# Kernel optimization log

Hardware: AMD Instinct MI355X
Metric: run time of the kernel (lower is better)

## Reference

```python
"""Hybrid decoder trunk: DEPTH layers, each = [parallel S5 state-space + forgetting-attention mixer, merged by per-channel sigmoid gates] followed by a SwiGLU FFN. Every sub-layer uses sandwich RMSNorm and adaLN shift/scale/gate from a per-sequence conditioning vector.

Inputs:  x (BATCH, SEQ, D_MODEL) float32, c (BATCH, D_MODEL) float32, per-layer parameters stacked on a leading DEPTH axis.
Output:  (BATCH, SEQ, D_MODEL).
"""
import math
import jax, jax.numpy as jnp
from jax import lax
import numpy as np

D_MODEL = 1024
BATCH = 8
SEQ = 4096
DEPTH = 2

SSM_GROUP_CH = 16
SSM_GROUPS = D_MODEL // 32
SSM_WIDTH = SSM_GROUPS * SSM_GROUP_CH
SSM_STATE = 64
DT_MIN = 1e-3
DT_MAX = 1e-1
EIG_CLIP = 1e-4
HEAD_DIM = 64
ATTN_HEADS = D_MODEL // 128
ATTN_WIDTH = ATTN_HEADS * HEAD_DIM
Q_BLOCK = 128
N_IN = SSM_WIDTH + 3 * ATTN_WIDTH + ATTN_HEADS + 2 * D_MODEL
D_FF = ((8 * D_MODEL + 3 * 256 - 1) // (3 * 256)) * 256
N_MOD = 6
RMS_EPS = 1e-6


def rmsnorm(x, g):
    xf = x.astype(jnp.float32)
    r = lax.rsqrt(jnp.mean(xf * xf, axis=-1, keepdims=True) + RMS_EPS)
    return (xf * r * g.astype(jnp.float32)).astype(x.dtype)


def _linear_recurrence(e1, e2):
    a1, b1 = e1
    a2, b2 = e2
    return a1 * a2, a2 * b1 + b2


def s5_branch(u, lam_re, lam_im, log_dt, b_re, b_im, c_re, c_im, d_skip, w_glu, b_glu):
    """u: (B, S, SSM_WIDTH) -> (B, S, SSM_WIDTH). Per group g: x_t = Lbar x_{t-1} + Bbar u_t, y_t = Re(C x_t) + D u_t, then GLU."""
    dtype = u.dtype
    bsz, s, _ = u.shape
    f32 = jnp.float32
    uf = u.astype(f32).reshape(bsz, s, SSM_GROUPS, SSM_GROUP_CH)
    lam = lax.complex(jnp.minimum(lam_re.astype(f32), -EIG_CLIP), lam_im.astype(f32))
    dt = jnp.exp(log_dt.astype(f32))[:, None]
    lam_bar = jnp.exp(lam * dt)
    b = lax.complex(b_re.astype(f32), b_im.astype(f32))
    b_bar = ((lam_bar - 1.0) / lam)[..., None] * b
    bu = jnp.einsum('bsgh,gph->bsgp', uf, b_bar)
    a = jnp.broadcast_to(lam_bar, bu.shape)
    _, states = lax.associative_scan(_linear_recurrence, (a, bu), axis=1)
    cm = lax.complex(c_re.astype(f32), c_im.astype(f32))
    y = jnp.real(jnp.einsum('bsgp,ghp->bsgh', states, cm))
    y = y + d_skip.astype(f32).reshape(SSM_GROUPS, SSM_GROUP_CH) * uf
    y = y.reshape(bsz, s, SSM_WIDTH).astype(dtype)
    z = jax.nn.gelu(y)
    return z * jax.nn.sigmoid(z @ w_glu + b_glu)


def forgetting_attention(q, k, v, f_logit, b_f):
    """q,k,v: (B,S,ATTN_WIDTH); f_logit: (B,S,H). logit[t,s] = q_t.k_s/sqrt(d) + sum_{s<j<=t} log f_j, causal."""
    bsz, s, _ = q.shape
    nb = s // Q_BLOCK
    f32 = jnp.float32
    q = q.reshape(bsz, s, ATTN_HEADS, HEAD_DIM).transpose(0, 2, 1, 3)
    k = k.reshape(bsz, s, ATTN_HEADS, HEAD_DIM).transpose(0, 2, 1, 3)
    v = v.reshape(bsz, s, ATTN_HEADS, HEAD_DIM).transpose(0, 2, 1, 3)
    log_f = jax.nn.log_sigmoid(f_logit.astype(f32) + b_f.astype(f32))
    cum = jnp.cumsum(log_f, axis=1).transpose(0, 2, 1)
    q_blocks = q.reshape(bsz, ATTN_HEADS, nb, Q_BLOCK, HEAD_DIM).transpose(2, 0, 1, 3, 4)
    cum_blocks = cum.reshape(bsz, ATTN_HEADS, nb, Q_BLOCK).transpose(2, 0, 1, 3)
    k_pos = jnp.arange(s)
    scale = HEAD_DIM ** -0.5

    def one_block(args):
        qb, cb, i = args
        logits = jnp.einsum('bhqd,bhkd->bhqk', qb, k).astype(f32) * scale
        logits = logits + cb[..., None] - cum[:, :, None, :]
        q_pos = i * Q_BLOCK + jnp.arange(Q_BLOCK)
        logits = jnp.where(k_pos[None, :] <= q_pos[:, None], logits, -jnp.inf)
        p = jax.nn.softmax(logits, axis=-1).astype(v.dtype)
        return jnp.einsum('bhqk,bhkd->bhqd', p, v)

    out = lax.map(one_block, (q_blocks, cum_blocks, jnp.arange(nb)))
    return out.transpose(1, 0, 3, 2, 4).reshape(bsz, s, ATTN_WIDTH)


def setup_inputs(seed: int = 0) -> dict:
    key = jax.random.key(seed)
    ks = jax.random.split(key, 32)
    f32 = jnp.float32
    nrm = lambda k, shape, s: jax.random.normal(k, shape, f32) * s
    L, D, G, P, H = DEPTH, D_MODEL, SSM_GROUPS, SSM_STATE, SSM_GROUP_CH
    lam_im0 = jnp.pi * jnp.arange(P, dtype=f32)
    return {
        "x": nrm(ks[0], (BATCH, SEQ, D), 1.0),
        "c": nrm(ks[1], (BATCH, D), 1.0),
        "w_ada": nrm(ks[2], (L, D, N_MOD * D), 0.5 * D ** -0.5),
        "b_ada": nrm(ks[3], (L, N_MOD * D), 0.02),
        "g_pre_mix": 1.0 + nrm(ks[4], (L, D), 0.02),
        "g_post_mix": 1.0 + nrm(ks[5], (L, D), 0.02),
        "g_pre_ffn": 1.0 + nrm(ks[6], (L, D), 0.02),
        "g_post_ffn": 1.0 + nrm(ks[7], (L, D), 0.02),
        "w_in": nrm(ks[8], (L, D, N_IN), D ** -0.5),
        "lam_re": -0.5 + nrm(ks[9], (L, G, P), 0.01),
        "lam_im": lam_im0 + nrm(ks[10], (L, G, P), 0.01),
        "log_dt": jax.random.uniform(ks[11], (L, G), f32, math.log(DT_MIN), math.log(DT_MAX)),
        "b_re": nrm(ks[12], (L, G, P, H), (2 * H) ** -0.5),
        "b_im": nrm(ks[13], (L, G, P, H), (2 * H) ** -0.5),
        "c_re": nrm(ks[14], (L, G, H, P), (2 * P) ** -0.5),
        "c_im": nrm(ks[15], (L, G, H, P), (2 * P) ** -0.5),
        "d_skip": nrm(ks[16], (L, SSM_WIDTH), 1.0),
        "w_glu": nrm(ks[17], (L, SSM_WIDTH, SSM_WIDTH), SSM_WIDTH ** -0.5),
        "b_glu": nrm(ks[18], (L, SSM_WIDTH), 0.02),
        "b_f": jax.random.uniform(ks[19], (L, ATTN_HEADS), f32, 1.0, 5.0),
        "w_pa": nrm(ks[20], (L, SSM_WIDTH, D), SSM_WIDTH ** -0.5),
        "w_pb": nrm(ks[21], (L, ATTN_WIDTH, D), ATTN_WIDTH ** -0.5),
        "w_o": nrm(ks[22], (L, D, D), D ** -0.5),
        "w_ffn_gate": nrm(ks[23], (L, D, D_FF), D ** -0.5),
        "w_ffn_up": nrm(ks[24], (L, D, D_FF), D ** -0.5),
        "w_ffn_down": nrm(ks[25], (L, D_FF, D), D_FF ** -0.5),
    }


def reference(x, c, w_ada, b_ada, g_pre_mix, g_post_mix, g_pre_ffn, g_post_ffn, w_in,
              lam_re, lam_im, log_dt, b_re, b_im, c_re, c_im, d_skip, w_glu, b_glu, b_f,
              w_pa, w_pb, w_o, w_ffn_gate, w_ffn_up, w_ffn_down):
    split_at = np.cumsum([SSM_WIDTH, ATTN_WIDTH, ATTN_WIDTH, ATTN_WIDTH, ATTN_HEADS, D_MODEL]).tolist()
    cond = jax.nn.silu(c)
    for l in range(DEPTH):
        mod = cond @ w_ada[l] + b_ada[l]
        shift_m, scale_m, gate_m, shift_f, scale_f, gate_f = jnp.split(mod[:, None, :], N_MOD, axis=-1)

        h = rmsnorm(x, g_pre_mix[l]) * (1.0 + scale_m) + shift_m
        proj = h @ w_in[l]
        u_ssm, q, k, v, f_logit, g_a, g_b = jnp.split(proj, split_at, axis=-1)
        y_ssm = s5_branch(u_ssm, lam_re[l], lam_im[l], log_dt[l], b_re[l], b_im[l],
                          c_re[l], c_im[l], d_skip[l], w_glu[l], b_glu[l])
        y_att = forgetting_attention(q, k, v, f_logit, b_f[l])
        merged = jax.nn.sigmoid(g_a) * (y_ssm @ w_pa[l]) + jax.nn.sigmoid(g_b) * (y_att @ w_pb[l])
        y = merged @ w_o[l]
        x = x + gate_m * rmsnorm(y, g_post_mix[l])

        h = rmsnorm(x, g_pre_ffn[l]) * (1.0 + scale_f) + shift_f
        y = (jax.nn.silu(h @ w_ffn_gate[l]) * (h @ w_ffn_up[l])) @ w_ffn_down[l]
        x = x + gate_f * rmsnorm(y, g_post_ffn[l])
    return x
```

## Files before the change

### kernel.hip

```cpp
#include <hip/hip_runtime.h>
#include <hip/hip_cooperative_groups.h>
#include <cstdio>
#include <cstdint>
namespace cg = cooperative_groups;
__device__ __forceinline__ int tid_now() { int t = threadIdx.x; asm volatile("" : "+v"(t)); return t; }
namespace pg8 {
#define PG8_LAS __attribute__((address_space(3)))
typedef unsigned short bf16_t;
typedef short bf16x8 __attribute__((ext_vector_type(8)));
typedef float f32x4 __attribute__((ext_vector_type(4)));
typedef unsigned u32x4 __attribute__((ext_vector_type(4)));
constexpr int BM = 256, BK = 64, HALF = 128, HTB = HALF * BK * 2  , STAGE_BYTES = 8 * HTB, NXCD = 8, WGM = 8;

__host__ __device__ __forceinline__ int lds_byte(int r, int c) { const int st = (r >> 4) * 2 + (c >> 5), rr = r & 15, cc = c & 31, ob = rr * 64 + cc * 2; return st * 1024 + (ob ^ (((ob >> 9) & 1) << 5)); }
__host__ __device__ __forceinline__ void stage_rc(int b, int& R, int& C) { const int st = b / 1024, sb = b % 1024, swz = sb ^ (((sb >> 9) & 1) << 5); R = (st >> 1) * 16 + swz / 64; C = (st & 1) * 32 + (swz % 64) / 2; }
__host__ __device__ __forceinline__ int perm32(int rho) { const int n = rho >> 4, i = rho & 15; return 8 * (i >> 2) + 4 * n + (i & 3); }

struct Unit { int pm, pn; };
struct Gemm { const bf16_t* A; const bf16_t* Bt; int K, lda, ldb; };

struct StaticOrder {
    int nM, nN, nwg, G, c;
    __host__ __device__ void init(int M, int N, int G_, int c_) { nM = M / BM; nN = N / BM; nwg = nM * nN; G = G_; c = c_; }
    __host__ __device__ bool next(int i, Unit& u) const {
// ... 398 lines not shown
  const bf16*vsrc=Vh+(long)(16*(wid&3)+(lane>>2))*DM+(wid>>2)*32+(lane&3)*8;
  const unsigned kdst=lds0+LDS_K+wid*1024, vdst=lds0+LDS_V+wid*1024;
  #define DMA_K(t,slot) do{ glds16(ksrc+(long)(t)*KVBLK*DM,(unsigned)__builtin_amdgcn_readfirstlane(kdst+(slot))); glds16(kxsrc+(long)(t)*KVBLK*8,(unsigned)__builtin_amdgcn_readfirstlane(lds0+LDS_K+8192+(slot))); }while(0)
  #define DMA_V(t,slot) glds16(vsrc+(long)(t)*KVBLK*DM,(unsigned)__builtin_amdgcn_readfirstlane(vdst+(slot)))
  const int vb0=(int)(lds0+LDS_V)+((lane>>4)&1)*32+(lane&3)*8+(4*hi+((lane&15)>>2))*64;
  const char*Kbase=shm+LDS_K; bf16x8 kf[8]; s16x4 kx[2];
  const lds_cptr shm3=(lds_cptr)shm; const lds_cptr kp0=shm3+LDS_K+hi*1024+r32*16; const lds_cptr vp0=shm3+LDS_V+((lane>>4)&1)*32+(lane&3)*8+(4*hi+((lane&15)>>2))*64;
  const int NT=(q0+QB)/KVBLK;
  DMA_K(0,0);DMA_V(0,0);DMA_K(1,SLOTB);
  bf16x8 qr[4];
  s16x4 qx; { const uint2 one3=make_uint2(0x3F803F80u,0x00003F80u); qx=__builtin_bit_cast(s16x4,one3); }
  #pragma unroll
  for(int d0=0;d0<4;++d0)qr[d0]=*reinterpret_cast<const bf16x8*>(&Qw[(long)r32*DM+d0*16+hi*8]);
  float l_reg=0.f;f32x16 o[2];o[0]=f32x16{};o[1]=f32x16{};f32x16 negm;
  _Pragma("unroll") for(int r=0;r<16;++r)negm[r]=cqv; asm volatile("":"+v"(negm));
  const int qrel=wid*QBLK+r32;
  #define CMASK(P0,P1,t) do{int jb_=(t)-(NT-4); if(jb_>=0)cmask(P0,P1,jb_,qrel,hi);}while(0)
  bool resc=false;
  #define START(P0,P1) do{ const float rm=rowmax(P0,P1); resc=false; \
    { const float dl=rm; \
      _Pragma("unroll") for(int r=0;r<16;++r){P0[r]=fsub_s(P0[r],dl);P1[r]=fsub_s(P1[r],dl);} \
      _Pragma("unroll") for(int r=0;r<16;++r)negm[r]=fsub_s(negm[r],dl); asm volatile("":"+v"(negm)); } \
    _Pragma("unroll") for(int r=0;r<16;++r)P0[r]=__builtin_amdgcn_exp2f(P0[r]); }while(0)
  #define RESC() do{ if(resc){ asm volatile("s_waitcnt lgkmcnt(0)":::"memory"); \
      _Pragma("unroll") for(int d_=0;d_<2;++d_) _Pragma("unroll") for(int r=0;r<16;++r)o[d_][r]*=wsf[crow(r,hi)]; } }while(0)
  f32x16 pA0,pA1,pB0,pB1;
  int sl_prev=0,sl_cur=0,sl_next=SLOTB;
  #define ROT() do{sl_prev=sl_cur;sl_cur=sl_next;sl_next=(sl_next==(NSLOT-1)*SLOTB)?0:sl_next+SLOTB;}while(0)
  DMA_K(2,2*SLOTB);
  WAIT_BAR(5);
  qkt(pA0,pA1,Kbase,qr,qx,negm,r32,hi);asm volatile("s_nop 15\n\ts_nop 7":"+v"(pA0),"+v"(pA1));CMASK(pA0,pA1,0);
  START(pA0,pA1);
  _Pragma("unroll") for(int r=0;r<16;++r)pA1[r]=__builtin_amdgcn_exp2f(pA1[r]);
  WAIT_BAR(0);
  DMA_K(3,0);DMA_V(1,SLOTB);
  ROT();
  kload8(kf,kp0+sl_cur); kloadx(kx,kp0+sl_cur);
  WAIT_BAR(3);
  s16x4 vlo[8],vhi[8]; u32x4 pw0,pw1,pw2,pw3;
  #define PKW(P,B) cvtpk_s(P[B],P[B+1])
  #define PAF(k) __builtin_bit_cast(bf16x8,pw##k)
  #define VFR(i) (bf16x8){vlo[i][0],vlo[i][1],vlo[i][2],vlo[i][3],vhi[i][0],vhi[i][1],vhi[i][2],vhi[i][3]}
  #define PIN(x) asm volatile("":"+v"(x))
  #define MX3(a,b,c) __builtin_fmaxf(__builtin_fmaxf((a),(b)),(c))
  #define GAPA(MF,A0,A1,A2,A3,W0,W1,PW) do{ MF; sacc+=A0; sacc+=A1; sacc+=A2; sacc+=A3; PIN(sacc); W0; W1; PIN(PW); SBAR(); }while(0)
  #define EX(v) __builtin_amdgcn_exp2f(v)
  #define GAPB(MF,X,B) do{ MF; X[B]=EX(X[B]); X[B+1]=EX(X[B+1]); X[B+2]=EX(X[B+2]); X[B+3]=EX(X[B+3]); PIN(X); SBAR(); }while(0)
  #define VRD(i) do{ vlo[i]=vtr(vp_+(((i)>>2)*4096+((i)&3)*1024)); vhi[i]=vtr(vp_+(((i)>>2)*4096+((i)&3)*1024+512)); }while(0)
  #define KRD(G,j) do{ if(G){ kload2(kf,kp0+sl_next,j); SBAR(); } }while(0)
  #define STEP(C0,C1,P0,P1,t,GK,GV,GL) do{ SBAR(); \
    const lds_cptr vp_=vp0+sl_prev; \
    C0=MFX(kx[0],qx,negm); C1=MFX(kx[1],qx,negm); SBAR(); \
    VRD(0); SBAR(); float sacc=(P0[0]+P0[1]); \
    GAPA(C0=__builtin_amdgcn_mfma_f32_32x32x16_bf16(kf[0],qr[0],C0,0,0,0), P0[2],P0[3],P0[4],P0[5],     pw0[0]=PKW(P0,0), pw0[1]=PKW(P0,2), pw0); \
    VRD(4); SBAR(); GAPA(C1=__builtin_amdgcn_mfma_f32_32x32x16_bf16(kf[1],qr[0],C1,0,0,0), P0[6],P0[7],P0[8],P0[9],     pw0[2]=PKW(P0,4), pw0[3]=PKW(P0,6), pw0); \
    VRD(1); SBAR(); GAPA(C0=__builtin_amdgcn_mfma_f32_32x32x16_bf16(kf[2],qr[1],C0,0,0,0),   P0[10],P0[11],P0[12],P0[13], pw1[0]=PKW(P0,8), pw1[1]=PKW(P0,10), pw1); \
    VRD(5); SBAR(); GAPA(C1=__builtin_amdgcn_mfma_f32_32x32x16_bf16(kf[3],qr[1],C1,0,0,0),   P0[14],P0[15],P1[0],P1[1],   pw1[2]=PKW(P0,12),pw1[3]=PKW(P0,14), pw1); \
    VRD(2); SBAR(); GAPA(C0=__builtin_amdgcn_mfma_f32_32x32x16_bf16(kf[4],qr[2],C0,0,0,0),   P1[2],P1[3],P1[4],P1[5],     pw2[0]=PKW(P1,0), pw2[1]=PKW(P1,2), pw2); \
    VRD(6); SBAR(); GAPA(C1=__builtin_amdgcn_mfma_f32_32x32x16_bf16(kf[5],qr[2],C1,0,0,0),   P1[6],P1[7],P1[8],P1[9],     pw2[2]=PKW(P1,4), pw2[3]=PKW(P1,6), pw2); \
    VRD(3); SBAR(); GAPA(C0=__builtin_amdgcn_mfma_f32_32x32x16_bf16(kf[6],qr[3],C0,0,0,0),   P1[10],P1[11],P1[12],P1[13], pw3[0]=PKW(P1,8), pw3[1]=PKW(P1,10), pw3); \
    VRD(7); SBAR(); GAPA(C1=__builtin_amdgcn_mfma_f32_32x32x16_bf16(kf[7],qr[3],C1,0,0,0),   P1[14],P1[15],0.f,0.f,       pw3[2]=PKW(P1,12),pw3[3]=PKW(P1,14), pw3); \
    l_reg+=sacc; \
    if(GK){DMA_K((t)+3,sl_cur);} if(GV){DMA_V((t)+1,sl_next);} \
    CMASK(C0,C1,t); \
    { float a=MX3(C0[0],C0[1],C1[0]),b=MX3(C0[2],C0[3],C1[1]); a=MX3(a,C1[2],C1[3]); \
      _Pragma("unroll") for(int r=4;r<16;r+=4){a=MX3(a,C0[r],C0[r+1]);b=MX3(b,C0[r+2],C0[r+3]);a=MX3(a,C1[r],C1[r+1]);b=MX3(b,C1[r+2],C1[r+3]);} \
      float rm=__builtin_fmaxf(a,b); { auto rr=__builtin_amdgcn_permlane32_swap(__float_as_uint(rm),__float_as_uint(rm),false,false); rm=__builtin_fmaxf(__uint_as_float(rr[0]),__uint_as_float(rr[1])); } \
      resc=false; \
      if(__builtin_expect(__any(rm>(float)THRL),0)){ const float dl=__builtin_fmaxf(rm,0.f); \
        _Pragma("unroll") for(int r=0;r<16;++r){C0[r]-=dl;C1[r]-=dl;} \
        _Pragma("unroll") for(int r=0;r<16;++r)negm[r]-=dl; asm volatile("":"+v"(negm)); \
        const float f=__builtin_amdgcn_exp2f(-dl); l_reg*=f; if(hi==0)wsf[r32]=f; resc=true; } } \
    SBAR(); \
    GAPB(o[0]=__builtin_amdgcn_mfma_f32_32x32x16_bf16(PAF(0),VFR(0),o[0],0,0,0), C0,0); \
    GAPB(o[1]=__builtin_amdgcn_mfma_f32_32x32x16_bf16(PAF(0),VFR(4),o[1],0,0,0), C0,4); \
    KRD(GL,0); GAPB(o[0]=__builtin_amdgcn_mfma_f32_32x32x16_bf16(PAF(1),VFR(1),o[0],0,0,0), C0,8); \
    KRD(GL,1); GAPB(o[1]=__builtin_amdgcn_mfma_f32_32x32x16_bf16(PAF(1),VFR(5),o[1],0,0,0), C0,12); \
    KRD(GL,2); GAPB(o[0]=__builtin_amdgcn_mfma_f32_32x32x16_bf16(PAF(2),VFR(2),o[0],0,0,0), C1,0); \
    KRD(GL,3); GAPB(o[1]=__builtin_amdgcn_mfma_f32_32x32x16_bf16(PAF(2),VFR(6),o[1],0,0,0), C1,4); \
    if(GL){ kloadx(kx,kp0+sl_next); SBAR(); } GAPB(o[0]=__builtin_amdgcn_mfma_f32_32x32x16_bf16(PAF(3),VFR(3),o[0],0,0,0), C1,8); \
    GAPB(o[1]=__builtin_amdgcn_mfma_f32_32x32x16_bf16(PAF(3),VFR(7),o[1],0,0,0), C1,12); \
    }while(0)
  int t=1;
  #undef CMASK
  #define CMASK(P0,P1,t) do{}while(0)
  for(;t+5<NT;t+=2){
    STEP(pB0,pB1,pA0,pA1,t,true,true,true);     WAIT_BAR(3); RESC(); ROT();
    STEP(pA0,pA1,pB0,pB1,t+1,true,true,true);   WAIT_BAR(3); RESC(); ROT();
  }
  #undef CMASK
  #define CMASK(P0,P1,t) do{int jb_=(t)-(NT-4); if(jb_>=0)cmask(P0,P1,jb_,qrel,hi);}while(0)
  #define ENDW(tt) do{ if((tt)+3<NT){WAIT_BAR(3);} else if((tt)+2<NT){WAIT_BAR(1);} else {WAIT_BAR(0);} }while(0)
  for(;t+1<NT;t+=2){
    STEP(pB0,pB1,pA0,pA1,t,(t+3<NT),(t+1<NT),(t+1<NT));       ENDW(t);   RESC(); ROT();
    STEP(pA0,pA1,pB0,pB1,t+1,(t+4<NT),(t+2<NT),(t+2<NT));     ENDW(t+1); RESC(); ROT();
  }
  STEP(pB0,pB1,pA0,pA1,NT-1,false,false,false); RESC();
  { float sacc=pB0[0]+pB0[1]; _Pragma("unroll") for(int r=2;r<16;++r)sacc+=pB0[r]; _Pragma("unroll") for(int r=0;r<16;++r)sacc+=pB1[r]; l_reg+=sacc;
    pw0=(u32x4){PKW(pB0,0),PKW(pB0,2),PKW(pB0,4),PKW(pB0,6)};pw1=(u32x4){PKW(pB0,8),PKW(pB0,10),PKW(pB0,12),PKW(pB0,14)};pw2=(u32x4){PKW(pB1,0),PKW(pB1,2),PKW(pB1,4),PKW(pB1,6)};pw3=(u32x4){PKW(pB1,8),PKW(pB1,10),PKW(pB1,12),PKW(pB1,14)};
    SBAR(); pv(o,vb0+sl_cur,PAF(0),PAF(1),PAF(2),PAF(3)); }
  #undef PKW
  #undef PAF
  #undef VFR
  #undef PIN
  #undef MX3
  #undef GAPA
  #undef GAPB
  #undef EX
  #undef VRD
  #undef KRD
  #undef STEP
  #undef ENDW
  {auto rr=__builtin_amdgcn_permlane32_swap(__float_as_uint(l_reg),__float_as_uint(l_reg),false,false);l_reg=__uint_as_float(rr[0])+__uint_as_float(rr[1]);}
  if(hi==0)wsf[32+r32]=l_reg;asm volatile("s_waitcnt lgkmcnt(0)":::"memory");
  float rli[16];
  #pragma unroll
  for(int r=0;r<16;++r)rli[r]=__builtin_amdgcn_rcpf(wsf[32+crow(r,hi)]);
  bf16*Ow=O+(rowbase+q0+wid*QBLK)*DM+h*D;
  { bf16*stg=(bf16*)(shm+LDS_OST)+wid*2048;
    #pragma unroll
    for(int r=0;r<16;++r){const int orow=crow(r,hi);
      #pragma unroll
      for(int d0=0;d0<2;++d0)stg[orow*64+d0*32+r32]=__float2bfloat16(o[d0][r]*rli[r]);}
    asm volatile("s_waitcnt lgkmcnt(0)":::"memory");
    #pragma unroll
    for(int i=0;i<4;++i){const int row=i*8+(lane>>3),ch=lane&7; const u32x4 v=*(const u32x4*)(stg+row*64+ch*8); ATTN_STORE16(Ow+(long)row*DM+ch*8,v);} }
  asm volatile("s_waitcnt lgkmcnt(0)\n\ts_barrier":::"memory");
  #undef DMA_K
  #undef DMA_V
  #undef CMASK
  #undef START
  #undef RESC
  #undef ROT
}
constexpr int ATTN_LDS_BYTES=LDS_BYTES;
struct AttnTensors { const bf16* Q; const bf16* K; const bf16* V; bf16* O; const float* CQ; const bf16* KX; };
struct AttnUnit { int bh; int qb; };
struct StaticOrder {
  int vcu;
  __device__ __forceinline__ explicit StaticOrder(int grid,int block):vcu((block%8)*(grid/8)+block/8){}
  __device__ __forceinline__ bool next(int i,AttnUnit&u)const{ if(i>=4)return false; const int s=vcu&3; u.bh=vcu>>2; u.qb=(i==0)?s:(i==1)?7-s:(i==2)?8+s:15-s; return true; }
  __device__ __forceinline__ void a_ready(const AttnUnit&)const{}
  __device__ __forceinline__ void done(const AttnUnit&)const{}
};
template<class Sched,int THRL=8> __device__ __forceinline__ void attn_phase(char*lds,const AttnTensors&T,const Sched&S){
  AttnUnit u;
  { unsigned*z=(unsigned*)lds; for(int s=0;s<NSLOT;++s) if(threadIdx.x<256) z[(LDS_K+s*SLOTB+9216)/4+threadIdx.x]=0u; }
  asm volatile("s_waitcnt lgkmcnt(0)\n\ts_barrier":::"memory");
  for(int i=0;S.next(i,u);++i){ S.a_ready(u); attn_unit<THRL>(u.bh/NHEAD,u.bh%NHEAD,u.qb,T.Q,T.K,T.V,T.O,T.CQ,T.KX,lds); S.done(u); }
}
#undef SBAR
#undef WAIT_BAR
}
#ifndef LAYER_UNROLL
#define LAYER_UNROLL _Pragma("unroll")
#endif
constexpr int NWAVES = 8;
constexpr int M = 32768, D = 1024, NPROJ = 4096, NIN = 4104, DFF = 2816, SEQL = 4096, NB = 8, NH = 8, NLAYER = 2;
constexpr float RMS_EPS = 1e-6f;
constexpr size_t MiB = 1u << 20;
constexpr size_t WS_MOD = 1 * MiB, WS_WF = 1 * MiB + 512 * 1024, WS_LAMT = 1 * MiB + 768 * 1024, WS_LF = 2 * MiB, WS_CQ = 3 * MiB, WS_KX = 4 * MiB, WS_W = 8 * MiB;
constexpr size_t W_IN = 0, W_GLU = 8 * MiB, W_MG = W_GLU + MiB / 2, W_O = W_MG + 2 * MiB, W_GU = W_O + 2 * MiB, W_DN = W_GU + 11 * MiB, W_G1 = W_DN + 11 * MiB / 2, W_S5W = W_G1 + 6 * MiB, W_LAYER = W_S5W + 4 * MiB;
constexpr size_t WS_XN = 88 * MiB, WS_PROJ = 152 * MiB, WS_HH = 152 * MiB, WS_Y = 328 * MiB, WS_ING = 408 * MiB, WS_Z = 456 * MiB, WS_MG = 408 * MiB, WS_END = 488 * MiB;
static_assert(WS_W + 2 * W_LAYER <= WS_XN, "weights fit");
constexpr int RING_OFF = 0, RING_BYTES = 131072, LDSCTL_OFF = 139264, LDS_BYTES = 147456;
#define LAS __attribute__((address_space(3)))
typedef unsigned short bf16;
typedef unsigned v4u __attribute__((ext_vector_type(4)));
typedef float f32x4 __attribute__((ext_vector_type(4)));
#define LDS_WAIT() asm volatile("s_waitcnt lgkmcnt(0)" ::: "memory")
__device__ __forceinline__ unsigned f2bf(float f) { unsigned u = __builtin_bit_cast(unsigned, f); return (u + 0x7fffu + ((u >> 16) & 1u)) >> 16; }
__device__ __forceinline__ unsigned pk2(float lo, float hi) { return f2bf(lo) | (f2bf(hi) << 16); }
__device__ __forceinline__ float bf2f(unsigned b) { return __uint_as_float(b << 16); }
__device__ __forceinline__ float wave_sum(float v) {
#pragma unroll
    for (int o = 1; o < 64; o <<= 1) v += __shfl_xor(v, o);
    return v;
}
struct Args { const float* in[26]; float* out; unsigned char* ws; int ph_lo, ph_hi; };
typedef const __attribute__((address_space(4))) char* kptr_t;
__device__ __forceinline__ const float* arg_ptr(int i) { kptr_t k = (kptr_t)__builtin_amdgcn_kernarg_segment_ptr(); asm volatile("" : "+s"(k)); return *(const float* const __attribute__((address_space(4)))*)(k + 8 * i); }
#define AIN(i) arg_ptr(i)
#define AOUT ((float*)arg_ptr(26))
#define AWS ((unsigned char*)arg_ptr(27))
enum { I_X = 0, I_C, I_WADA, I_BADA, I_GPREMIX, I_GPOSTMIX, I_GPREFFN, I_GPOSTFFN, I_WIN, I_LAMRE, I_LAMIM, I_LOGDT, I_BRE, I_BIM, I_CRE, I_CIM, I_DSKIP, I_WGLU, I_BGLU, I_BF, I_WPA, I_WPB, I_WO, I_WGATE, I_WUP, I_WDOWN };

__device__ __forceinline__ void tr_item(const float* W, int ldw, int k0, int c0, bf16* WT, int ldd, int drow0, int kofs, LAS float* scr, int lane) {
#pragma unroll 8
    for (int i = 0; i < 32; ++i) { const int kk = 2 * i + (lane >> 5); scr[kk * 33 + (lane & 31)] = W[(size_t)(k0 + kk) * ldw + c0 + (lane & 31)]; }
    LDS_WAIT(); asm volatile("" ::: "memory");
    const int c = lane & 7;
#pragma unroll
    for (int j = 0; j < 4; ++j) { const int n = (lane >> 3) + 8 * j; const LAS float* s = scr + (8 * c) * 33 + n;
        v4u o; o.x = pk2(s[0 * 33], s[1 * 33]); o.y = pk2(s[2 * 33], s[3 * 33]); o.z = pk2(s[4 * 33], s[5 * 33]); o.w = pk2(s[6 * 33], s[7 * 33]);
        *(v4u*)(WT + (size_t)(drow0 + n) * ldd + kofs + k0 + 8 * c) = o; }
    LDS_WAIT(); asm volatile("" ::: "memory");
}
constexpr int TI_WIN = 16 * 64, TI_GLU = 8 * 16, TI_PA = 8 * 32, TI_O = 16 * 32, TI_FF = 16 * 88, TI_DN = 44 * 32;
constexpr int TI_LAYER = 2 * TI_WIN + TI_GLU + 2 * TI_PA + TI_O + 2 * TI_FF + TI_DN;
__device__ __forceinline__ void p0_transposes(const Args& a, LAS unsigned char* lds, int gw, int ngw, int wave, int lane) {
    LAS float* scr = (LAS float*)(lds + wave * 16384);
    for (int it = gw; it < NLAYER * TI_LAYER; it += ngw) {
        const int l = it / TI_LAYER; int r = it % TI_LAYER;
        bf16* wb = (bf16*)(AWS + WS_W + (size_t)l * W_LAYER);
        if (r < 2 * TI_WIN) { const int seg = r / TI_WIN; r %= TI_WIN; const int kb = r / 64, nb = r % 64;
            tr_item(AIN(I_WIN) + (size_t)l * D * NIN, NIN, 64 * kb, seg * 2056 + 32 * nb, (bf16*)((unsigned char*)wb + W_IN), D, seg * 2048 + 32 * nb, 0, scr, lane); continue; } r -= 2 * TI_WIN;
        if (r < TI_GLU) { const int kb = r / 16, nb = r % 16; tr_item(AIN(I_WGLU) + (size_t)l * 512 * 512, 512, 64 * kb, 32 * nb, (bf16*)((unsigned char*)wb + W_GLU), 512, 32 * nb, 0, scr, lane); continue; } r -= TI_GLU;
        if (r < 2 * TI_PA) { const int seg = r / TI_PA; r %= TI_PA; const int kb = r / 32, nb = r % 32;
            tr_item(AIN(seg ? I_WPB : I_WPA) + (size_t)l * 512 * D, D, 64 * kb, 32 * nb, (bf16*)((unsigned char*)wb + W_MG), D, 32 * nb, seg * 512, scr, lane); continue; } r -= 2 * TI_PA;
        if (r < TI_O) { const int kb = r / 32, nb = r % 32; tr_item(AIN(I_WO) + (size_t)l * D * D, D, 64 * kb, 32 * nb, (bf16*)((unsigned char*)wb + W_O), D, 32 * nb, 0, scr, lane); continue; } r -= TI_O;
        if (r < 2 * TI_FF) { const int seg = r / TI_FF; r %= TI_FF; const int kb = r / 88, nb = r % 88; const int n0 = 32 * nb;
            tr_item(AIN(seg ? I_WUP : I_WGATE) + (size_t)l * D * DFF, DFF, 64 * kb, n0, (bf16*)((unsigned char*)wb + W_GU), D, (n0 / 128) * 256 + (n0 % 128) + seg * 128, 0, scr, lane); continue; } r -= 2 * TI_FF;
        { const int kb = r / 32, nb = r % 32; tr_item(AIN(I_WDOWN) + (size_t)l * DFF * D, D, 64 * kb, 32 * nb, (bf16*)((unsigned char*)wb + W_DN), DFF, 32 * nb, 0, scr, lane); }
    }
}
__device__ __forceinline__ void p0_mod(const Args& a, LAS unsigned char* lds, int tid, int wave, int lane, int bx, int G) {
    LAS float* sc = (LAS float*)lds;
    LAS float* part = (LAS float*)(lds + 32768);
    const float* c = AIN(I_C);
    for (int i = tid; i < NB * D; i += 512) { const float v = c[i]; sc[i] = v / (1.0f + __expf(-v)); }
    __syncthreads();
    float* MOD = (float*)(AWS + WS_MOD);
    for (int it = bx; it < NLAYER * 96; it += G) {
        const int l = it / 96, col = (it % 96) * 64 + lane;
        const float* w = AIN(I_WADA) + (size_t)l * D * 6144 + col;
        float acc[8] = {0.f, 0.f, 0.f, 0.f, 0.f, 0.f, 0.f, 0.f};
#pragma unroll 4
        for (int k = 128 * wave; k < 128 * wave + 128; ++k) { const float wv = w[(size_t)k * 6144];
#pragma unroll
            for (int b = 0; b < 8; ++b) acc[b] += sc[b * D + k] * wv; }
#pragma unroll
        for (int b = 0; b < 8; ++b) part[(wave * 8 + b) * 64 + lane] = acc[b];
        __syncthreads();
        { const int b = tid >> 6; float s = 0.f;
#pragma unroll
          for (int w8 = 0; w8 < 8; ++w8) s += part[(w8 * 8 + b) * 64 + lane];
          MOD[((size_t)l * 8 + b) * 6144 + col] = s + AIN(I_BADA)[(size_t)l * 6144 + col]; }
        __syncthreads();
    }
}
__device__ __forceinline__ void p0_s5(const Args& a, LAS unsigned char* lds, int tid, int it) {
    const int l = it >> 5, g = it & 31;
    LAS float* LB = (LAS float*)lds;
    LAS float* BB = LB + 64 * 17 * 2;
    LAS float* CC = BB + 64 * 16 * 2;
    LAS float* FAC = CC + 16 * 64 * 2;
    LAS float* KERN = FAC + 128;
    const size_t lg = (size_t)l * 32 + g;
    if (tid < 64) { const int p = tid;
        const float lre = fminf(AIN(I_LAMRE)[lg * 64 + p], -1e-4f), lim = AIN(I_LAMIM)[lg * 64 + p], dt = __expf(AIN(I_LOGDT)[lg]);
        const float mag = expf(lre * dt), th = lim * dt, kk = rintf(th * 0.15915494309189535f);
        float rr = fmaf(-kk, 6.2831854820251465f, th); rr = fmaf(kk, 1.7484556e-7f, rr);
        const float br = mag * cosf(rr), bi = mag * sinf(rr);
        float pr = 1.f, pi = 0.f;
        for (int d = 0; d <= 16; ++d) { LB[(p * 17 + d) * 2] = pr; LB[(p * 17 + d) * 2 + 1] = pi; const float nr = pr * br - pi * bi, ni = pr * bi + pi * br; pr = nr; pi = ni; }
        const float nr = br - 1.f, ni = bi, den = lre * lre + lim * lim;
        FAC[2 * p] = (nr * lre + ni * lim) / den; FAC[2 * p + 1] = (ni * lre - nr * lim) / den;
        float* LT = (float*)(AWS + WS_LAMT) + (lg * 64 + p) * 2; LT[0] = LB[(p * 17 + 16) * 2]; LT[1] = LB[(p * 17 + 16) * 2 + 1];
    }
    __syncthreads();
    for (int i = tid; i < 1024; i += 512) { const int p = i >> 4;
        const float br = AIN(I_BRE)[lg * 1024 + i], bi = AIN(I_BIM)[lg * 1024 + i], fr = FAC[2 * p], fi = FAC[2 * p + 1];
        BB[2 * i] = fr * br - fi * bi; BB[2 * i + 1] = fr * bi + fi * br;
        CC[2 * i] = AIN(I_CRE)[lg * 1024 + i]; CC[2 * i + 1] = AIN(I_CIM)[lg * 1024 + i]; }
    __syncthreads();
    for (int i = tid; i < 4096; i += 512) { const int d = i >> 8, ho = (i >> 4) & 15, hi = i & 15; float s = 0.f;
        for (int p = 0; p < 64; ++p) { const float cr = CC[(ho * 64 + p) * 2], ci = CC[(ho * 64 + p) * 2 + 1], lr = LB[(p * 17 + d) * 2], li = LB[(p * 17 + d) * 2 + 1], br = BB[(p * 16 + hi) * 2], bi = BB[(p * 16 + hi) * 2 + 1];
            const float tr = cr * lr - ci * li, ti = cr * li + ci * lr; s += tr * br - ti * bi; }
        KERN[i] = s; }
    __syncthreads();
    bf16* G1 = (bf16*)(AWS + WS_W + (size_t)l * W_LAYER + W_G1) + (size_t)g * 256 * 384;
    bf16* SW = (bf16*)(AWS + WS_W + (size_t)l * W_LAYER + W_S5W) + (size_t)g * 256 * 256;
    for (int i = tid; i < 256 * 192; i += 512) { const int n = i / 192, c2 = (i % 192) * 2, t = n >> 4, ho = n & 15; float v[2];
#pragma unroll
        for (int e = 0; e < 2; ++e) { const int col = c2 + e;
            if (col < 256) { const int s = col >> 4, hi = col & 15; v[e] = (t >= s) ? KERN[((t - s) * 16 + ho) * 16 + hi] : 0.f; }
            else { const int p = (col - 256) >> 1, ri = col & 1; const float cr = CC[(ho * 64 + p) * 2], ci = CC[(ho * 64 + p) * 2 + 1], lr = LB[(p * 17 + t + 1) * 2], li = LB[(p * 17 + t + 1) * 2 + 1];
                v[e] = ri ? -(cr * li + ci * lr) : (cr * lr - ci * li); } }
        *(unsigned*)(G1 + (size_t)n * 384 + c2) = pk2(v[0], v[1]); }
    for (int i = tid; i < 256 * 128; i += 512) { const int n = i >> 7, c2 = (i & 127) * 2; float v[2];
#pragma unroll
        for (int e = 0; e < 2; ++e) { const int col = c2 + e, s = col >> 4, hi = col & 15;
            if (n < 128) { const int p = n >> 1, ri = n & 1; const float lr = LB[(p * 17 + 15 - s) * 2], li = LB[(p * 17 + 15 - s) * 2 + 1], br = BB[(p * 16 + hi) * 2], bi = BB[(p * 16 + hi) * 2 + 1];
                v[e] = ri ? (lr * bi + li * br) : (lr * br - li * bi); } else v[e] = 0.f; }
        *(unsigned*)(SW + (size_t)n * 256 + c2) = pk2(v[0], v[1]); }
    __syncthreads();
}
struct RN { const float* xin; const bf16* y; float* xout; const float* gate; const float* gpost; const float* gpre; const float* scale; const float* shift; bf16* xn; const float* bf; float* lf; };
__device__ __forceinline__ void resnorm_phase(const RN& P, const float* wf_g, LAS unsigned char* lds, int tid, int wave, int lane, int gw, int ngw) {
    LAS float* WFL = (LAS float*)lds;
    if (P.lf) { for (int i = tid; i < 2048; i += 512) ((LAS f32x4*)WFL)[i] = ((const f32x4*)wf_g)[i]; __syncthreads(); }
    for (int m = gw; m < M; m += ngw) {
        const int b = m >> 12;
        f32x4 v[4];
#pragma unroll
        for (int j = 0; j < 4; ++j) v[j] = *((const f32x4*)(P.xin + (size_t)m * D) + lane + 64 * j);
        if (P.y) {
            f32x4 yy[4]; float s = 0.f;
#pragma unroll
            for (int j = 0; j < 4; ++j) { const uint2 w = *((const uint2*)(P.y + (size_t)m * D) + lane + 64 * j); yy[j] = (f32x4){bf2f(w.x & 0xffffu), bf2f(w.x >> 16), bf2f(w.y & 0xffffu), bf2f(w.y >> 16)};
                s += (yy[j].x * yy[j].x + yy[j].y * yy[j].y) + (yy[j].z * yy[j].z + yy[j].w * yy[j].w); }
            const float rstd = rsqrtf(wave_sum(s) * (1.f / D) + RMS_EPS);
#pragma unroll
            for (int j = 0; j < 4; ++j) { const f32x4 gt = *((const f32x4*)(P.gate + (size_t)b * 6144) + lane + 64 * j), gp = *((const f32x4*)P.gpost + lane + 64 * j);
                v[j] = v[j] + gt * (yy[j] * rstd * gp); *((f32x4*)(P.xout + (size_t)m * D) + lane + 64 * j) = v[j]; }
        }
        if (P.gpre) {
            float s = 0.f;
#pragma unroll
            for (int j = 0; j < 4; ++j) s += (v[j].x * v[j].x + v[j].y * v[j].y) + (v[j].z * v[j].z + v[j].w * v[j].w);
            const float rstd = rsqrtf(wave_sum(s) * (1.f / D) + RMS_EPS);
            float fa[8] = {0.f, 0.f, 0.f, 0.f, 0.f, 0.f, 0.f, 0.f};
#pragma unroll
            for (int j = 0; j < 4; ++j) { const f32x4 gp = *((const f32x4*)P.gpre + lane + 64 * j), sc = *((const f32x4*)(P.scale + (size_t)b * 6144) + lane + 64 * j), sh = *((const f32x4*)(P.shift + (size_t)b * 6144) + lane + 64 * j);
                const f32x4 h = v[j] * rstd * gp * (sc + 1.0f) + sh;
                *((uint2*)(P.xn + (size_t)m * D) + lane + 64 * j) = make_uint2(pk2(h.x, h.y), pk2(h.z, h.w));
                if (P.lf) {
#pragma unroll
                    for (int i = 0; i < 4; ++i) { const LAS f32x4* wp = (const LAS f32x4*)(WFL + (size_t)(256 * j + 4 * lane + i) * 8); const f32x4 w0 = wp[0], w1 = wp[1]; const float hv = h[i];
                        fa[0] += hv * w0.x; fa[1] += hv * w0.y; fa[2] += hv * w0.z; fa[3] += hv * w0.w; fa[4] += hv * w1.x; fa[5] += hv * w1.y; fa[6] += hv * w1.z; fa[7] += hv * w1.w; } } }
            if (P.lf) {
#pragma unroll
                for (int q = 0; q < 8; ++q) fa[q] = wave_sum(fa[q]);
                if (lane < 8) { float f = fa[0];
#pragma unroll
                    for (int q = 1; q < 8; ++q) f = (lane == q) ? fa[q] : f;
                    const float vv = f + P.bf[lane]; P.lf[(size_t)m * 8 + lane] = fminf(vv, 0.f) - __logf(1.0f + __expf(-fabsf(vv))); } }
        }
    }
}
__device__ __forceinline__ void cumsum_item(const Args& a, LAS unsigned char* lds, int tid, int wave, int lane, int it) {
    const int b = it >> 3, hh = it & 7;
    const float* LF = (const float*)(AWS + WS_LF); float* CQ = (float*)(AWS + WS_CQ); v4u* KX = (v4u*)(AWS + WS_KX);
    LAS double* sh = (LAS double*)lds;
    double v[8], tot = 0.0;
#pragma unroll
    for (int i = 0; i < 8; ++i) { v[i] = (double)LF[((size_t)b * SEQL + 8 * tid + i) * 8 + hh]; tot += v[i]; }
    double inc = tot;
#pragma unroll
    for (int o = 1; o < 64; o <<= 1) { const double t = __shfl_up(inc, o); if (lane >= o) inc += t; }
    if (lane == 63) sh[wave] = inc;
    __syncthreads();
    double run = inc - tot;
    for (int w = 0; w < wave; ++w) run += sh[w];
#pragma unroll
    for (int i = 0; i < 8; ++i) { run += v[i]; const float c2 = (float)(run * 1.4426950408889634);
        const size_t idx = ((size_t)(b * NH + hh)) * SEQL + 8 * tid + i; CQ[idx] = c2;
        const float nv = -c2; const unsigned h1 = f2bf(nv); const float r1 = nv - bf2f(h1); const unsigned h2 = f2bf(r1); const float r2 = r1 - bf2f(h2); const unsigned h3 = f2bf(r2);
        KX[idx] = (v4u){h1 | (h2 << 16), h3, 0u, 0u}; }
    __syncthreads();
}

__global__ void __launch_bounds__(NWAVES * 64, 2) mk_fwd(Args a) {
    extern __shared__ __attribute__((aligned(16))) unsigned char lds_raw[];
    cg::grid_group grid = cg::this_grid();
    LAS unsigned char* lds = (LAS unsigned char*)lds_raw;
#define TID_DEFS const int tid = tid_now(), lane = tid & 63, wave = __builtin_amdgcn_readfirstlane(tid >> 6); const int gw = vcu * NWAVES + wave, ngw = G * NWAVES; (void)gw; (void)ngw; (void)lane
    const int G = gridDim.x, bx = blockIdx.x;
    const int vcu = (G % 8 == 0) ? (bx % 8) * (G / 8) + bx / 8 : bx;
#define WS_DEFS unsigned char* ws = AWS; float* MOD = (float*)(ws + WS_MOD); bf16* XN = (bf16*)(ws + WS_XN); bf16* PROJ = (bf16*)(ws + WS_PROJ); bf16* HH = (bf16*)(ws + WS_HH); bf16* YB = (bf16*)(ws + WS_Y); \
    bf16* ING = (bf16*)(ws + WS_ING); bf16* ZB = (bf16*)(ws + WS_Z); bf16* MG = (bf16*)(ws + WS_MG); (void)MOD; (void)XN; (void)PROJ; (void)HH; (void)YB; (void)ING; (void)ZB; (void)MG
#ifndef PHASE_MASK
#define PHASE_MASK 0x7ff
#endif
#define IN(p) (a.ph_lo <= (p) && (p) < a.ph_hi)
#define EN(k) (((PHASE_MASK) >> (k)) & 1)
#define SEAM(p) do { if (IN(p) && IN((p) + 1)) grid.sync(); } while (0)
    if (EN(9) && IN(0)) {
        TID_DEFS; WS_DEFS;
        p0_mod(a, lds, tid, wave, lane, bx, G);
        for (int it = G - 1 - bx; it < NLAYER * 32; it += G) p0_s5(a, lds, tid, it);
        __syncthreads();
        p0_transposes(a, lds, gw, ngw, wave, lane);
        for (int i = bx * 512 + tid; i < NLAYER * D * 8; i += G * 512) { const int l = i / (D * 8), r = i % (D * 8); ((float*)(ws + WS_WF))[i] = AIN(I_WIN)[(size_t)l * D * NIN + (size_t)(r >> 3) * NIN + 2048 + (r & 7)]; }
    }
    SEAM(0);
    if (EN(10) && IN(1)) {
        TID_DEFS; WS_DEFS;
        RN P{AIN(I_X), nullptr, nullptr, nullptr, nullptr, AIN(I_GPREMIX), MOD + 1024, MOD, XN, AIN(I_BF), (float*)(ws + WS_LF)};
        resnorm_phase(P, (const float*)(ws + WS_WF), lds, tid, wave, lane, gw, ngw);
    }
    SEAM(1);
    LAYER_UNROLL
    for (int l = 0; l < NLAYER; ++l) {
        const int pb = 2 + 9 * l;
#define L_DEFS WS_DEFS; unsigned char* wb = ws + WS_W + (size_t)l * W_LAYER; const float* modl = MOD + (size_t)l * 8 * 6144; (void)wb; (void)modl
        if (EN(0) && IN(pb + 0)) {
            TID_DEFS;
            L_DEFS;
            for (int it = bx; it < NB * NH; it += G) cumsum_item(a, lds, tid, wave, lane, it);
            pg8::Gemm g{XN, (const bf16*)(wb + W_IN), D, D, D}; pg8::StaticOrder S; S.init(M, NPROJ, G, bx);
            pg8::EpiWin E{PROJ, ING, attn_body::C2};
            pg8::gemm_phase<pg8::EpiWin, pg8::StaticOrder, true, true>(lds + RING_OFF, g, S, E);
        }
        SEAM(pb + 0);
        if (EN(1) && IN(pb + 1)) {
            L_DEFS;
#ifndef NO_S5
            if (bx < 256) { const int g5 = bx >> 3, b5 = bx & 7;
                pg8::OneUnit S{g5 * 8 + b5, g5};
                { pg8::Gemm g{ING, (const bf16*)(wb + W_S5W), 256, 384, 256}; pg8::EpiS5E E{ING, (const float*)(ws + WS_LAMT) + ((size_t)l * 32 + g5) * 128};
                  pg8::gemm_phase<pg8::EpiS5E, pg8::OneUnit, false, true>(lds + RING_OFF, g, S, E); }
                { pg8::Gemm g{ING, (const bf16*)(wb + W_G1), 384, 384, 384}; pg8::EpiS5Main E{ING, AIN(I_DSKIP) + (size_t)l * 512, ZB};
                  pg8::gemm_phase<pg8::EpiS5Main, pg8::OneUnit, false, true>(lds + RING_OFF, g, S, E); } }
#endif
            __syncthreads();
            const attn_body::AttnTensors AT{(const attn_body::bf16*)(PROJ + 512), (const attn_body::bf16*)(PROJ + 1024), (const attn_body::bf16*)(PROJ + 1536), (attn_body::bf16*)(PROJ + 512), (const float*)(ws + WS_CQ), (const attn_body::bf16*)(ws + WS_KX)};
            const attn_body::StaticOrder S(G, bx);
#ifndef NO_ATTN
            attn_body::attn_phase<attn_body::StaticOrder>((char*)lds_raw + RING_OFF, AT, S);
#endif
        }
        SEAM(pb + 1);
        if (EN(2) && IN(pb + 2)) {
            L_DEFS;
            pg8::Gemm g{ZB, (const bf16*)(wb + W_GLU), 512, 512, 512}; pg8::StaticOrder S; S.init(M, 512, G, bx);
            pg8::EpiGlu E{ZB, AIN(I_BGLU) + (size_t)l * 512, PROJ};
            pg8::gemm_phase<pg8::EpiGlu, pg8::StaticOrder, true, true>(lds + RING_OFF, g, S, E);
        }
        SEAM(pb + 2);
        if (EN(3) && IN(pb + 3)) {
            L_DEFS;
            pg8::Gemm g{PROJ, (const bf16*)(wb + W_MG), D, NPROJ, D}; pg8::StaticOrder S; S.init(M, D, G, bx);
            pg8::EpiMerge E{PROJ, MG, 8};
            pg8::gemm_phase<pg8::EpiMerge, pg8::StaticOrder, true, true>(lds + RING_OFF, g, S, E);
        }
        SEAM(pb + 3);
        if (EN(4) && IN(pb + 4)) {
            L_DEFS;
            pg8::Gemm g{MG, (const bf16*)(wb + W_O), D, D, D}; pg8::StaticOrder S; S.init(M, D, G, bx);
            pg8::EpiBf16<0> E{YB, D, nullptr, 0, 0, 1.f};
            pg8::gemm_phase<pg8::EpiBf16<0>, pg8::StaticOrder, true, true>(lds + RING_OFF, g, S, E);
        }
        SEAM(pb + 4);
        if (EN(5) && IN(pb + 5)) {
            TID_DEFS;
            L_DEFS;
            RN P{l == 0 ? AIN(I_X) : AOUT, YB, AOUT, modl + 2048, AIN(I_GPOSTMIX) + (size_t)l * D, AIN(I_GPREFFN) + (size_t)l * D, modl + 4096, modl + 3072, XN, nullptr, nullptr};
            resnorm_phase(P, nullptr, lds, tid, wave, lane, gw, ngw);
        }
        SEAM(pb + 5);
        if (EN(6) && IN(pb + 6)) {
            L_DEFS;
            pg8::Gemm g{XN, (const bf16*)(wb + W_GU), D, D, D}; pg8::StaticOrder S; S.init(M, 2 * DFF, G, bx);
            pg8::EpiSwiglu E{HH};
            pg8::gemm_phase<pg8::EpiSwiglu, pg8::StaticOrder, true, true>(lds + RING_OFF, g, S, E);
        }
        SEAM(pb + 6);
        if (EN(7) && IN(pb + 7)) {
            L_DEFS;
            pg8::Gemm g{HH, (const bf16*)(wb + W_DN), DFF, DFF, DFF}; pg8::StaticOrder S; S.init(M, D, G, bx);
            pg8::EpiBf16<0> E{YB, D, nullptr, 0, 0, 1.f};
            pg8::gemm_phase<pg8::EpiBf16<0>, pg8::StaticOrder, true, true>(lds + RING_OFF, g, S, E);
        }
        SEAM(pb + 7);
        if (EN(8) && IN(pb + 8)) {
            TID_DEFS;
            L_DEFS;
            const bool nx = (l + 1 < NLAYER); const float* modn = MOD + (size_t)(l + 1) * 8 * 6144;
            RN P{AOUT, YB, AOUT, modl + 5120, AIN(I_GPOSTFFN) + (size_t)l * D, nx ? AIN(I_GPREMIX) + (size_t)(l + 1) * D : nullptr, nx ? modn + 1024 : nullptr, nx ? modn : nullptr, XN, nx ? AIN(I_BF) + (size_t)(l + 1) * 8 : nullptr, nx ? (float*)(ws + WS_LF) : nullptr};
            resnorm_phase(P, (const float*)(ws + WS_WF) + (size_t)(l + 1) * D * 8, lds, tid, wave, lane, gw, ngw);
        }
        SEAM(pb + 8);
    }
}

extern "C" void kernel_launch(void* const* d_in, const int* in_sizes, int n_in, void* d_out, int out_size, void* d_ws, size_t ws_size, hipStream_t stream) {
    static int grid = 0;
    if (grid == 0) {
        if (n_in != 26 || out_size != M * D || ws_size < WS_END) { fprintf(stderr, "kernel_launch: unexpected problem: n_in %d out %d ws %zu (need %zu)\n", n_in, out_size, ws_size, (size_t)WS_END); grid = -1; return; }
        int dev = 0, cus = 0, per_cu = 0;
        hipGetDevice(&dev); hipDeviceGetAttribute(&cus, hipDeviceAttributeMultiprocessorCount, dev);
        if (hipFuncSetAttribute((const void*)mk_fwd, hipFuncAttributeMaxDynamicSharedMemorySize, LDS_BYTES) != hipSuccess) { fprintf(stderr, "kernel_launch: hipFuncSetAttribute failed\n"); grid = -1; return; }
        hipOccupancyMaxActiveBlocksPerMultiprocessor(&per_cu, (const void*)mk_fwd, NWAVES * 64, LDS_BYTES);
        (void)hipGetLastError();
        if (per_cu < 1) per_cu = 1;
        grid = cus * per_cu;
        if (grid != 256) fprintf(stderr, "kernel_launch: grid %d (cus %d x %d): this kernel is laid out for 256 workgroups\n", grid, cus, per_cu);
    }
    if (grid < 0) return;
    Args a{};
    for (int i = 0; i < 26; ++i) a.in[i] = (const float*)d_in[i];
    a.out = (float*)d_out; a.ws = (unsigned char*)d_ws;
#ifndef MK_SPLIT
    a.ph_lo = 0; a.ph_hi = 2 + 9 * NLAYER;
    void* args[] = {&a};
    hipError_t e = hipLaunchCooperativeKernel((const void*)mk_fwd, dim3(grid), dim3(NWAVES * 64), args, LDS_BYTES, stream);
    if (e != hipSuccess) fprintf(stderr, "kernel_launch: cooperative launch failed: %s (grid %d)\n", hipGetErrorString(e), grid);
#else
    for (int ph = 0; ph < 2 + 9 * NLAYER; ++ph) { a.ph_lo = ph; a.ph_hi = ph + 1; void* args[] = {&a};
        hipError_t e = hipLaunchCooperativeKernel((const void*)mk_fwd, dim3(grid), dim3(NWAVES * 64), args, LDS_BYTES, stream);
        if (e != hipSuccess) { fprintf(stderr, "kernel_launch: launch %d failed: %s\n", ph, hipGetErrorString(e)); break; } }
#endif
}
```

Measured before the change: 3.621 ms.

## Replace cooperative grid.sync with hierarchical per-XCD atomic barrier

Replaces grid.sync at most phase seams with a two-level barrier: blocks first arrive on a per-XCD counter, and the last arriver on each XCD then joins a top-level counter. The barrier learns its per-XCD block counts after the first seam, using counters zeroed at kernel start. The aim is to cut grid-wide synchronisation cost by keeping most atomic traffic within each XCD. It also adds REP_* repeat macros (all set to 1) and a PROBE_SYNCS hook for timing experiments. The risks are correctness of the hand-written memory ordering, reuse of the workspace head for barrier words, and spin-timeout fallbacks.

```diff
diff --git a/kernel.hip b/kernel.hip
--- a/kernel.hip
+++ b/kernel.hip
@@ -574,6 +574,16 @@
 #undef SBAR
 #undef WAIT_BAR
 }
+#define REP_P0 1
+#define REP_WIN 1
+#define REP_S5 1
+#define REP_GLU 1
+#define REP_MG 1
+#define REP_WO 1
+#define REP_RN 1
+#define REP_GU 1
+#define REP_DN 1
+#define PROBE_SYNCS 0
 #ifndef LAYER_UNROLL
 #define LAYER_UNROLL _Pragma("unroll")
 #endif
@@ -599,6 +609,74 @@
     for (int o = 1; o < 64; o <<= 1) v += __shfl_xor(v, o);
     return v;
 }
+#define XB_TMO      128
+#define XB_XCNT(j)  (256  + 64 * (j))
+#define XB_XSUB(j)  (1280 + 64 * (j))
+#define XB_XGEN(j)  (2304 + 64 * (j))
+#define XB_TOP      3328
+#define XB_TOPGEN   3392
+#define XCD_BAR_WORDS 3456
+#define XB_SPIN_CAP (1u << 18)
+
+__device__ __forceinline__ unsigned xb_ld(unsigned* p)              { return __hip_atomic_load(p, __ATOMIC_RELAXED, __HIP_MEMORY_SCOPE_AGENT); }
+__device__ __forceinline__ unsigned xb_add(unsigned* p, unsigned v) { return __hip_atomic_fetch_add(p, v, __ATOMIC_RELAXED, __HIP_MEMORY_SCOPE_AGENT); }
+__device__ __forceinline__ unsigned xb_xcc_id() { return (unsigned)__builtin_amdgcn_s_getreg((3 << 11) | 20) & 0xFu; }
+#define XB_SPIN(cond, bar) do { unsigned _sp = 0; while (cond) { __builtin_amdgcn_s_sleep(1); \
+    if ((++_sp & 255u) == 0u) { if (xb_ld(&(bar)[XB_TMO])) break; if (_sp > XB_SPIN_CAP) { atomicAdd(&(bar)[XB_TMO], 1u); break; } } } } while (0)
+
+struct XcdBarrier {
+    unsigned* bar; unsigned x;
+    volatile LAS unsigned* st;
+};
+
+__device__ __forceinline__ XcdBarrier xcd_barrier_post(unsigned* bar, volatile LAS unsigned* st) {
+    XcdBarrier b; b.bar = bar; b.x = xb_xcc_id(); b.st = st;
+    if (threadIdx.x == 0) (void)xb_add(&bar[XB_XCNT(b.x)], 1u);
+    return b;
+}
+__device__ __forceinline__ void xcd_barrier_complete(unsigned* bar, unsigned x, unsigned& nloc, unsigned& nx) {
+    const unsigned G = gridDim.x * gridDim.y * gridDim.z;
+    unsigned sum, cnt, mine, sp = 0u;
+    for (;;) {
+        sum = 0u; cnt = 0u; mine = 0u;
+#pragma unroll
+        for (unsigned j = 0; j < 16; ++j) { const unsigned c = xb_ld(&bar[XB_XCNT(j)]); sum += c; cnt += (c > 0u) ? 1u : 0u; mine = (j == x) ? c : mine; }
+        if (sum == G) break;
+        __builtin_amdgcn_s_sleep(1);
+        if ((++sp & 255u) == 0u) { if (xb_ld(&bar[XB_TMO])) break; if (sp > XB_SPIN_CAP) { atomicAdd(&bar[XB_TMO], 1u); break; } }
+    }
+    nloc = mine > 0u ? mine : 1u; nx = cnt > 0u ? cnt : 1u;
+}
+
+__device__ __forceinline__ void xcd_barrier(const XcdBarrier& b) {
+    asm volatile("s_waitcnt vmcnt(0)" ::: "memory");
+    __syncthreads();
+    if (threadIdx.x == 0) {
+        unsigned* bar = b.bar;
+        __builtin_amdgcn_s_waitcnt(0);
+        unsigned nloc = b.st[0], nx = b.st[1];
+        if (nloc == 0u) { xcd_barrier_complete(bar, b.x, nloc, nx); b.st[0] = nloc; b.st[1] = nx; }
+        const unsigned old = xb_add(&bar[XB_XSUB(b.x)], 1u);
+        const unsigned gen = old / nloc;
+        if (old + 1u == (gen + 1u) * nloc) {
+            __builtin_amdgcn_fence(__ATOMIC_RELEASE, "agent");
+            asm volatile("s_waitcnt vmcnt(0)" ::: "memory");
+            const unsigned og = xb_add(&bar[XB_TOP], 1u);
+            const unsigned tg = og / nx;
+            if (og + 1u == (tg + 1u) * nx) xb_add(&bar[XB_TOPGEN], 1u);
+            else XB_SPIN(xb_ld(&bar[XB_TOPGEN]) == tg, bar);
+            __builtin_amdgcn_fence(__ATOMIC_ACQUIRE, "agent");
+            xb_add(&bar[XB_XGEN(b.x)], 1u);
+            asm volatile("s_waitcnt vmcnt(0)" ::: "memory");
+        } else {
+            XB_SPIN(xb_ld(&bar[XB_XGEN(b.x)]) == gen, bar);
+            __builtin_amdgcn_fence(__ATOMIC_ACQUIRE, "agent");
+            asm volatile("s_waitcnt vmcnt(0)" ::: "memory");
+        }
+    }
+    __syncthreads();
+}
+
 struct Args { const float* in[26]; float* out; unsigned char* ws; int ph_lo, ph_hi; };
 typedef const __attribute__((address_space(4))) char* kptr_t;
 __device__ __forceinline__ const float* arg_ptr(int i) { kptr_t k = (kptr_t)__builtin_amdgcn_kernarg_segment_ptr(); asm volatile("" : "+s"(k)); return *(const float* const __attribute__((address_space(4)))*)(k + 8 * i); }
@@ -786,15 +864,21 @@
 #define PHASE_MASK 0x7ff
 #endif
 #define IN(p) (a.ph_lo <= (p) && (p) < a.ph_hi)
+    { const int t0 = tid_now(); if (t0 < 64) ((LAS unsigned*)(lds + LDSCTL_OFF))[t0] = 0u;
+      if (bx == 0 && a.ph_lo == 0) { unsigned* bw = (unsigned*)AWS; for (int i = t0; i < XCD_BAR_WORDS; i += 512) bw[i] = 0u; }
+      __syncthreads(); }
 #define EN(k) (((PHASE_MASK) >> (k)) & 1)
-#define SEAM(p) do { if (IN(p) && IN((p) + 1)) grid.sync(); } while (0)
+#define SEAM(p) do { if (IN(p) && IN((p) + 1)) { if ((p) == 0) { grid.sync(); (void)xcd_barrier_post((unsigned*)AWS, (volatile LAS unsigned*)(lds + LDSCTL_OFF + 32)); } \
+        else { XcdBarrier xb_; xb_.bar = (unsigned*)AWS; xb_.x = xb_xcc_id(); xb_.st = (volatile LAS unsigned*)(lds + LDSCTL_OFF + 32); xcd_barrier(xb_); } } } while (0)
     if (EN(9) && IN(0)) {
         TID_DEFS; WS_DEFS;
+        for (int rp = 0; rp < REP_P0; ++rp) {
         p0_mod(a, lds, tid, wave, lane, bx, G);
         for (int it = G - 1 - bx; it < NLAYER * 32; it += G) p0_s5(a, lds, tid, it);
         __syncthreads();
         p0_transposes(a, lds, gw, ngw, wave, lane);
         for (int i = bx * 512 + tid; i < NLAYER * D * 8; i += G * 512) { const int l = i / (D * 8), r = i % (D * 8); ((float*)(ws + WS_WF))[i] = AIN(I_WIN)[(size_t)l * D * NIN + (size_t)(r >> 3) * NIN + 2048 + (r & 7)]; }
+        __syncthreads(); }
     }
     SEAM(0);
     if (EN(10) && IN(1)) {
@@ -803,6 +887,7 @@
         resnorm_phase(P, (const float*)(ws + WS_WF), lds, tid, wave, lane, gw, ngw);
     }
     SEAM(1);
+    for (int rp = 0; rp < PROBE_SYNCS; ++rp) SEAM(1);
     LAYER_UNROLL
     for (int l = 0; l < NLAYER; ++l) {
         const int pb = 2 + 9 * l;
@@ -813,13 +898,13 @@
             for (int it = bx; it < NB * NH; it += G) cumsum_item(a, lds, tid, wave, lane, it);
             pg8::Gemm g{XN, (const bf16*)(wb + W_IN), D, D, D}; pg8::StaticOrder S; S.init(M, NPROJ, G, bx);
             pg8::EpiWin E{PROJ, ING, attn_body::C2};
-            pg8::gemm_phase<pg8::EpiWin, pg8::StaticOrder, true, true>(lds + RING_OFF, g, S, E);
+            for (int rp = 0; rp < REP_WIN; ++rp) pg8::gemm_phase<pg8::EpiWin, pg8::StaticOrder, true, true>(lds + RING_OFF, g, S, E);
         }
         SEAM(pb + 0);
         if (EN(1) && IN(pb + 1)) {
             L_DEFS;
 #ifndef NO_S5
-            if (bx < 256) { const int g5 = bx >> 3, b5 = bx & 7;
+            for (int rp = 0; rp < REP_S5; ++rp) if (bx < 256) { const int g5 = bx >> 3, b5 = bx & 7;
                 pg8::OneUnit S{g5 * 8 + b5, g5};
                 { pg8::Gemm g{ING, (const bf16*)(wb + W_S5W), 256, 384, 256}; pg8::EpiS5E E{ING, (const float*)(ws + WS_LAMT) + ((size_t)l * 32 + g5) * 128};
                   pg8::gemm_phase<pg8::EpiS5E, pg8::OneUnit, false, true>(lds + RING_OFF, g, S, E); }
@@ -838,42 +923,42 @@
             L_DEFS;
             pg8::Gemm g{ZB, (const bf16*)(wb + W_GLU), 512, 512, 512}; pg8::StaticOrder S; S.init(M, 512, G, bx);
             pg8::EpiGlu E{ZB, AIN(I_BGLU) + (size_t)l * 512, PROJ};
-            pg8::gemm_phase<pg8::EpiGlu, pg8::StaticOrder, true, true>(lds + RING_OFF, g, S, E);
+            for (int rp = 0; rp < REP_GLU; ++rp) pg8::gemm_phase<pg8::EpiGlu, pg8::StaticOrder, true, true>(lds + RING_OFF, g, S, E);
         }
         SEAM(pb + 2);
         if (EN(3) && IN(pb + 3)) {
             L_DEFS;
             pg8::Gemm g{PROJ, (const bf16*)(wb + W_MG), D, NPROJ, D}; pg8::StaticOrder S; S.init(M, D, G, bx);
             pg8::EpiMerge E{PROJ, MG, 8};
-            pg8::gemm_phase<pg8::EpiMerge, pg8::StaticOrder, true, true>(lds + RING_OFF, g, S, E);
+            for (int rp = 0; rp < REP_MG; ++rp) pg8::gemm_phase<pg8::EpiMerge, pg8::StaticOrder, true, true>(lds + RING_OFF, g, S, E);
         }
         SEAM(pb + 3);
         if (EN(4) && IN(pb + 4)) {
             L_DEFS;
             pg8::Gemm g{MG, (const bf16*)(wb + W_O), D, D, D}; pg8::StaticOrder S; S.init(M, D, G, bx);
             pg8::EpiBf16<0> E{YB, D, nullptr, 0, 0, 1.f};
-            pg8::gemm_phase<pg8::EpiBf16<0>, pg8::StaticOrder, true, true>(lds + RING_OFF, g, S, E);
+            for (int rp = 0; rp < REP_WO; ++rp) pg8::gemm_phase<pg8::EpiBf16<0>, pg8::StaticOrder, true, true>(lds + RING_OFF, g, S, E);
         }
         SEAM(pb + 4);
         if (EN(5) && IN(pb + 5)) {
             TID_DEFS;
             L_DEFS;
             RN P{l == 0 ? AIN(I_X) : AOUT, YB, AOUT, modl + 2048, AIN(I_GPOSTMIX) + (size_t)l * D, AIN(I_GPREFFN) + (size_t)l * D, modl + 4096, modl + 3072, XN, nullptr, nullptr};
-            resnorm_phase(P, nullptr, lds, tid, wave, lane, gw, ngw);
+            for (int rp = 0; rp < (l == 0 ? REP_RN : 1); ++rp) resnorm_phase(P, nullptr, lds, tid, wave, lane, gw, ngw);
         }
         SEAM(pb + 5);
         if (EN(6) && IN(pb + 6)) {
             L_DEFS;
             pg8::Gemm g{XN, (const bf16*)(wb + W_GU), D, D, D}; pg8::StaticOrder S; S.init(M, 2 * DFF, G, bx);
             pg8::EpiSwiglu E{HH};
-            pg8::gemm_phase<pg8::EpiSwiglu, pg8::StaticOrder, true, true>(lds + RING_OFF, g, S, E);
+            for (int rp = 0; rp < REP_GU; ++rp) pg8::gemm_phase<pg8::EpiSwiglu, pg8::StaticOrder, true, true>(lds + RING_OFF, g, S, E);
         }
         SEAM(pb + 6);
         if (EN(7) && IN(pb + 7)) {
             L_DEFS;
             pg8::Gemm g{HH, (const bf16*)(wb + W_DN), DFF, DFF, DFF}; pg8::StaticOrder S; S.init(M, D, G, bx);
             pg8::EpiBf16<0> E{YB, D, nullptr, 0, 0, 1.f};
-            pg8::gemm_phase<pg8::EpiBf16<0>, pg8::StaticOrder, true, true>(lds + RING_OFF, g, S, E);
+            for (int rp = 0; rp < REP_DN; ++rp) pg8::gemm_phase<pg8::EpiBf16<0>, pg8::StaticOrder, true, true>(lds + RING_OFF, g, S, E);
         }
         SEAM(pb + 7);
         if (EN(8) && IN(pb + 8)) {
```

After: 3.268 ms. 9.7% less time.
